# Optimization experiments

Hardware: AMD Instinct MI355X
Metric: run time of the kernel (lower is better)

Reference implementation:

```python
"""Two-layer hybrid decoder trunk (causal), interleaved token mixers.

Layer i uses token mixer (i mod 2):
  mixer 0: LongNet-style mixture of dilated sliding-window attentions. Three head
           groups with (window, dilation) = (128,1), (512,4), (2048,16). Keys are
           gathered by stride (sequence split by residue mod dilation), then a
           banded causal window of 128 sub-steps (plus self). The per-position
           outputs of the groups are mixed with weights s_g / sum_g s_g, where s_g
           is each group's softmax denominator.
  mixer 1: differential attention (two softmax maps per head, difference with a
           learned lambda, headwise RMSNorm, (1 - lambda_init) scaling).
Every layer: pre-RMSNorm -> mixer -> residual; pre-RMSNorm -> squared-ReLU MLP ->
residual; per-layer input embedding p[i] projected to D_MODEL, gated by a sigmoid
of the normalised residual, added to the residual. One final RMSNorm.
A single T5 relative-position bias table (32 causal log buckets x 16 columns) is
shared by all layers and added to every attention logit.

Inputs:  x (BATCH, SEQ, D_MODEL), p (DEPTH, BATCH, SEQ, 256), parameters.
Output:  (BATCH, SEQ, D_MODEL)
"""
import math
import jax, jax.numpy as jnp
from jax import lax

D_MODEL = 1024
BATCH = 2
SEQ = 8192
DEPTH = 2

PLE_DIM = 256
N_MIXERS = 2
HEAD_DIM = 64
BLOCK = 128
DIL_CONFIGS = ((128, 1), (512, 4), (2048, 16))
N_GROUPS_A = len(DIL_CONFIGS)
HEADS_A = D_MODEL // HEAD_DIM
HEADS_B = D_MODEL // (2 * HEAD_DIM)
D_FF = 4 * D_MODEL
N_BUCKETS = 32
MAX_DISTANCE = 2048
N_BIAS_HEADS = 16
EPS = 1e-6
N_LAYERS_A = (DEPTH + 1) // 2
N_LAYERS_B = DEPTH // 2


def rmsnorm(x, g):
    xf = x.astype(jnp.float32)
    y = xf * lax.rsqrt(jnp.mean(xf * xf, axis=-1, keepdims=True) + EPS)
    return (y * g.astype(jnp.float32)).astype(x.dtype)


def rel_bucket(dist):
    """T5 causal bucketing of distance (query pos - key pos), int32 >= 0."""
    n = jnp.maximum(dist, 0)
    max_exact = N_BUCKETS // 2
    nf = jnp.maximum(n, 1).astype(jnp.float32)
    large = max_exact + (jnp.log(nf / max_exact) / math.log(MAX_DISTANCE / max_exact)
                         * (N_BUCKETS - max_exact)).astype(jnp.int32)
    large = jnp.minimum(large, N_BUCKETS - 1)
    return jnp.where(n < max_exact, n, large)


def dilated_group_attention(q, k, v, window, dilation, rel_table):
    """q,k,v: (B,T,H,Dh). Query t attends to t, t-d, ..., t-window.
    Returns out (B,T,H,Dh) and log softmax denominator (B,T,H) in float32."""
    B, T, H, Dh = q.shape
    span = dilation * BLOCK
    Tp = -(-T // span) * span
    L = Tp // dilation
    nb = L // BLOCK
    sub_window = window // dilation

    def to_blocks(t):
        t = jnp.pad(t, ((0, 0), (0, Tp - T), (0, 0), (0, 0)))
        t = t.reshape(B, L, dilation, H, Dh).transpose(0, 2, 1, 3, 4)
        return t.reshape(B, dilation, nb, BLOCK, H, Dh)

    def with_prev(t):
        prev = jnp.pad(t, ((0, 0), (0, 0), (1, 0), (0, 0), (0, 0), (0, 0)))[:, :, :-1]
        return jnp.concatenate([prev, t], axis=3)

    qb = to_blocks(q)
    kw = with_prev(to_blocks(k))
    vw = with_prev(to_blocks(v))

    logits = jnp.einsum('bdnqhe,bdnkhe->bdnhqk', qb, kw,
                        preferred_element_type=jnp.float32) * (Dh ** -0.5)
    qi = jnp.arange(BLOCK)[:, None]
    kj = jnp.arange(2 * BLOCK)[None, :]
    sub_dist = qi + BLOCK - kj
    band = (sub_dist >= 0) & (sub_dist <= sub_window)
    not_first = (jnp.arange(nb) > 0)[:, None, None]
    valid = band[None] & (not_first | (kj >= BLOCK)[None])
    bias = rel_table[rel_bucket(sub_dist * dilation)]
    logits = logits + bias.transpose(2, 0, 1).astype(jnp.float32)[None, None, None]
    logits = jnp.where(valid[None, None, :, None], logits, -jnp.inf)
    lse = jax.nn.logsumexp(logits, axis=-1)
    probs = jnp.exp(logits - lse[..., None])
    out = jnp.einsum('bdnhqk,bdnkhe->bdnqhe', probs.astype(v.dtype), vw)

    out = out.reshape(B, dilation, L, H, Dh).transpose(0, 2, 1, 3, 4).reshape(B, Tp, H, Dh)[:, :T]
    lse = lse.transpose(0, 1, 2, 4, 3).reshape(B, dilation, L, H)
    lse = lse.transpose(0, 2, 1, 3).reshape(B, Tp, H)[:, :T]
    return out, lse


def dilated_mixture_attention(h, w_qkv, w_o, rel_table):
    """h: (B,T,D). One combined projection to 3 groups x (q,k,v) x 16 heads x 64."""
    B, T, _ = h.shape
    qkv = (h @ w_qkv).reshape(B, T, N_GROUPS_A, 3, HEADS_A, HEAD_DIM)
    outs, lses = [], []
    for g, (window, dilation) in enumerate(DIL_CONFIGS):
        o, l = dilated_group_attention(qkv[:, :, g, 0], qkv[:, :, g, 1], qkv[:, :, g, 2],
                                       window, dilation, rel_table)
        outs.append(o)
        lses.append(l)
    alpha = jax.nn.softmax(jnp.stack(lses, axis=0), axis=0)
    o = jnp.sum(alpha[..., None].astype(h.dtype) * jnp.stack(outs, axis=0), axis=0)
    return o.reshape(B, T, D_MODEL) @ w_o


def differential_attention(h, w_qkv, w_o, lq1, lk1, lq2, lk2, subln_g, rel_table, lambda_init):
    """h: (B,T,D). Causal Diff-Transformer attention, swept over 128-query blocks."""
    B, T, _ = h.shape
    q, k, v = jnp.split(h @ w_qkv, 3, axis=-1)
    q = q.reshape(B, T, HEADS_B, 2, HEAD_DIM)
    k = k.reshape(B, T, HEADS_B, 2, HEAD_DIM)
    v = v.reshape(B, T, HEADS_B, 2 * HEAD_DIM)
    lam = (jnp.exp(jnp.sum(lq1.astype(jnp.float32) * lk1.astype(jnp.float32)))
           - jnp.exp(jnp.sum(lq2.astype(jnp.float32) * lk2.astype(jnp.float32)))
           + lambda_init)
    nq = T // BLOCK
    qb = q.reshape(B, nq, BLOCK, HEADS_B, 2, HEAD_DIM).transpose(1, 0, 2, 3, 4, 5)
    starts = jnp.arange(nq, dtype=jnp.int32) * BLOCK
    kpos = jnp.arange(T, dtype=jnp.int32)
    table = rel_table.reshape(N_BUCKETS, HEADS_B, 2)
    scale = HEAD_DIM ** -0.5

    def one_block(args):
        qblk, start = args
        dist = (start + jnp.arange(BLOCK, dtype=jnp.int32))[:, None] - kpos[None, :]
        bias = table[rel_bucket(dist)].transpose(2, 3, 0, 1).astype(jnp.float32)
        logits = jnp.einsum('bqhje,bkhje->bhjqk', qblk, k,
                            preferred_element_type=jnp.float32) * scale + bias
        logits = jnp.where(dist >= 0, logits, -jnp.inf)
        probs = jax.nn.softmax(logits, axis=-1)
        attn = probs[:, :, 0] - lam * probs[:, :, 1]
        return jnp.einsum('bhqk,bkhe->bqhe', attn.astype(v.dtype), v)

    o = lax.map(one_block, (qb, starts))
    o = o.transpose(1, 0, 2, 3, 4).reshape(B, T, HEADS_B, 2 * HEAD_DIM)
    o = rmsnorm(o, subln_g) * (1.0 - lambda_init)
    return o.reshape(B, T, D_MODEL) @ w_o


def squared_relu_mlp(h, w1, w2):
    a = jax.nn.relu(h @ w1)
    return (a * a) @ w2


def setup_inputs(seed: int = 0) -> dict:
    key = jax.random.key(seed)
    ks = jax.random.split(key, 20)
    f32 = jnp.float32

    def w(k, shape, fan_in):
        return jax.random.normal(k, shape, f32) * fan_in ** -0.5

    def gain(k, shape):
        return 1.0 + 0.02 * jax.random.normal(k, shape, f32)

    return {
        "x": jax.random.normal(ks[0], (BATCH, SEQ, D_MODEL), f32),
        "p": jax.random.normal(ks[1], (DEPTH, BATCH, SEQ, PLE_DIM), f32),
        "rel_bias": 0.5 * jax.random.normal(ks[2], (N_BUCKETS, N_BIAS_HEADS), f32),
        "a_w_qkv": w(ks[3], (N_LAYERS_A, D_MODEL, N_GROUPS_A * 3 * HEADS_A * HEAD_DIM), D_MODEL),
        "a_w_o": w(ks[4], (N_LAYERS_A, D_MODEL, D_MODEL), D_MODEL),
        "b_w_qkv": w(ks[5], (N_LAYERS_B, D_MODEL, 3 * D_MODEL), D_MODEL),
        "b_w_o": w(ks[6], (N_LAYERS_B, D_MODEL, D_MODEL), D_MODEL),
        "b_lambda_q1": 0.1 * jax.random.normal(ks[7], (N_LAYERS_B, HEAD_DIM), f32),
        "b_lambda_k1": 0.1 * jax.random.normal(ks[8], (N_LAYERS_B, HEAD_DIM), f32),
        "b_lambda_q2": 0.1 * jax.random.normal(ks[9], (N_LAYERS_B, HEAD_DIM), f32),
        "b_lambda_k2": 0.1 * jax.random.normal(ks[10], (N_LAYERS_B, HEAD_DIM), f32),
        "b_subln": gain(ks[11], (N_LAYERS_B, 2 * HEAD_DIM)),
        "norm_mix": gain(ks[12], (DEPTH, D_MODEL)),
        "norm_mlp": gain(ks[13], (DEPTH, D_MODEL)),
        "w_ff1": w(ks[14], (DEPTH, D_MODEL, D_FF), D_MODEL),
        "w_ff2": w(ks[15], (DEPTH, D_FF, D_MODEL), D_FF),
        "norm_ple": gain(ks[16], (DEPTH, D_MODEL)),
        "w_ple_gate": w(ks[17], (DEPTH, D_MODEL, D_MODEL), D_MODEL),
        "w_ple_proj": w(ks[18], (DEPTH, PLE_DIM, D_MODEL), PLE_DIM),
        "final_norm": gain(ks[19], (D_MODEL,)),
    }


def reference(x, p, rel_bias, a_w_qkv, a_w_o, b_w_qkv, b_w_o, b_lambda_q1, b_lambda_k1,
              b_lambda_q2, b_lambda_k2, b_subln, norm_mix, norm_mlp, w_ff1, w_ff2,
              norm_ple, w_ple_gate, w_ple_proj, final_norm):
    h = x
    for i in range(DEPTH):
        hn = rmsnorm(h, norm_mix[i])
        j = i // N_MIXERS
        if i % N_MIXERS == 0:
            mix = dilated_mixture_attention(hn, a_w_qkv[j], a_w_o[j], rel_bias)
        else:
            lambda_init = 0.8 - 0.6 * math.exp(-0.3 * i)
            mix = differential_attention(hn, b_w_qkv[j], b_w_o[j], b_lambda_q1[j], b_lambda_k1[j],
                                         b_lambda_q2[j], b_lambda_k2[j], b_subln[j], rel_bias,
                                         lambda_init)
        h = h + mix
        h = h + squared_relu_mlp(rmsnorm(h, norm_mlp[i]), w_ff1[i], w_ff2[i])
        gate = jax.nn.sigmoid(rmsnorm(h, norm_ple[i]) @ w_ple_gate[i])
        h = h + gate * (p[i] @ w_ple_proj[i])
    return rmsnorm(h, final_norm)
```

## Files before the change

kernel.hip:

```cpp
#include <hip/hip_runtime.h>
#include <cstdio>
#include <cstdint>

constexpr int BATCH = 2, T = 8192, D = 1024, M = BATCH * T, FF = 4096, PLE = 256;
constexpr int NQKV_A = 9216, NQKV_B = 3072;
constexpr float EPS = 1e-6f;
constexpr float LOG2E = 1.4426950408889634f;
constexpr float C2 = 0.125f * LOG2E;
constexpr int NWAVES_C = 8;
constexpr int GBT_N = 2048;

typedef unsigned short bf16;
typedef short bf16x8 __attribute__((ext_vector_type(8)));
typedef float f32x4 __attribute__((ext_vector_type(4)));
typedef unsigned v4u __attribute__((ext_vector_type(4)));
typedef unsigned v2u __attribute__((ext_vector_type(2)));
#define LAS __attribute__((address_space(3)))
#define GAS __attribute__((address_space(1)))

constexpr size_t MiB = 1u << 20;
constexpr size_t WS_CTL = 0, CTL_ZERO_BYTES = 1 * MiB;
constexpr size_t WS_GBT = 1 * MiB;
constexpr size_t WS_SSQ = 1 * MiB + 256 * 1024;
constexpr size_t SSQ_STRIDE = 256 * 1024;
// ... 536 lines not shown
#undef ENDW
    int tidE = threadIdx.x; asm volatile("" : "+v"(tidE)); const int laneE = tidE & 63, r32E = laneE & 31, hiE = laneE >> 5;
    { auto rr = __builtin_amdgcn_permlane32_swap(__float_as_uint(l_reg), __float_as_uint(l_reg), false, false); l_reg = __uint_as_float(rr[0]) + __uint_as_float(rr[1]); }
    if constexpr (MODE == 0) {
        if (hiE == 0) wsf[32 + r32E] = l_reg; asm volatile("s_waitcnt lgkmcnt(0)" ::: "memory");
        float rli[16];
#pragma unroll
        for (int r = 0; r < 16; ++r) rli[r] = __builtin_amdgcn_rcpf(wsf[32 + crow(r, hiE)]);
        bf16h* Ow = U.O + (long)(q0 + wid * QBLK) * DM;
        ALDS unsigned short* stg = (ALDS unsigned short*)(shm + LDS_OST) + wid * 2048;
#pragma unroll
        for (int r = 0; r < 16; ++r) { const int orow = crow(r, hiE);
#pragma unroll
            for (int d0 = 0; d0 < 2; ++d0) stg[orow * 64 + d0 * 32 + r32E] = __builtin_bit_cast(unsigned short, (__bf16)(o[d0][r] * rli[r])); }
        asm volatile("s_waitcnt lgkmcnt(0)" ::: "memory");
#pragma unroll
        for (int i = 0; i < 4; ++i) { const int row = i * 8 + (laneE >> 3), ch = laneE & 7; const u32x4 v = *(const ALDS u32x4*)(stg + row * 64 + ch * 8); *(u32x4*)(Ow + (long)row * DM + ch * 8) = v; }
    } else {
        const int srow = q0 + wid * QBLK + r32E; const long tok = (long)U.tok0 + (long)srow * U.dil;
        float lse_g = mhat + __builtin_amdgcn_logf(l_reg);
        float ca = 0.f, cg = __builtin_amdgcn_rcpf(l_reg), lse_new = lse_g;
        if (U.g > 0) { const float la = U.LSEp[tok * 16]; const float Mx = __builtin_fmaxf(la, lse_g); const float wa = __builtin_amdgcn_exp2f(la - Mx), wg = __builtin_amdgcn_exp2f(lse_g - Mx);
            const float inv = __builtin_amdgcn_rcpf(wa + wg); ca = wa * inv; cg = wg * inv * cg; lse_new = Mx + __builtin_amdgcn_logf(wa + wg); }
        if (hiE == 0) { wsf[r32E] = ca; wsf[32 + r32E] = cg; U.LSEp[tok * 16] = lse_new; }
        asm volatile("s_waitcnt lgkmcnt(0)" ::: "memory");
        ALDS float* stg = (ALDS float*)(shm + LDS_OST) + wid * 2048;
#pragma unroll
        for (int r = 0; r < 16; ++r) { const int orow = crow(r, hiE); const float sc = wsf[32 + orow];
#pragma unroll
            for (int d0 = 0; d0 < 2; ++d0) stg[orow * 64 + d0 * 32 + r32E] = o[d0][r] * sc; }
        asm volatile("s_waitcnt lgkmcnt(0)" ::: "memory");
#pragma unroll
        for (int i = 0; i < 4; ++i) { const int row = i * 8 + (laneE >> 3), ch = laneE & 7;
            const f32x4 a0 = *(const ALDS f32x4*)(stg + row * 64 + ch * 8), a1 = *(const ALDS f32x4*)(stg + row * 64 + ch * 8 + 4);
            bf16h* mp = U.MIXp + ((long)U.tok0 + (long)(q0 + wid * QBLK + row) * U.dil) * DM + ch * 8;
            f32x4 r0 = a0, r1 = a1;
            if (U.g > 0) { const float car = wsf[row]; const u32x4 pv_ = *(const u32x4*)mp;
                r0[0] += car * bflo(pv_.x); r0[1] += car * bfhi(pv_.x); r0[2] += car * bflo(pv_.y); r0[3] += car * bfhi(pv_.y);
                r1[0] += car * bflo(pv_.z); r1[1] += car * bfhi(pv_.z); r1[2] += car * bflo(pv_.w); r1[3] += car * bfhi(pv_.w); }
            u32x4 w; w.x = cvtpk_s(r0[0], r0[1]); w.y = cvtpk_s(r0[2], r0[3]); w.z = cvtpk_s(r1[0], r1[1]); w.w = cvtpk_s(r1[2], r1[3]);
            *(u32x4*)mp = w; }
    }
    asm volatile("s_waitcnt lgkmcnt(0)\n\ts_barrier" ::: "memory");
#undef DMA_K
#undef DMA_V
#undef BIAS
#undef START
#undef RESC
#undef ROT
#undef NEARCHK
}
struct G2 { static constexpr int LDS_V = NSLOT * SLOTB, LDS_WS = LDS_V + NSLOT * 2 * SLOTB, LDS_OST = LDS_WS + NW * 64 * 4, LDS_TBL = LDS_OST + NW * 4096, NTBL = GUARD + 1856, LDS_END = LDS_TBL + NTBL * 4; };
static_assert(G2::LDS_END + G2::NTBL * 4 <= 131072, "attention (V128) LDS map (two tables)");
template <int THRL> __device__ __forceinline__ void attn_unit_v128(const UnitDesc& U, lds_ptr shm) {
    int tid_ = threadIdx.x; asm volatile("" : "+v"(tid_));
    const int tid = tid_, lane = tid & 63, r32 = lane & 31, hi = lane >> 5; const int wid = __builtin_amdgcn_readfirstlane(tid >> 6);
    const int q0 = U.q0;
    const bf16h* Qw = U.Q + (long)(q0 + wid * QBLK) * DM;
    const bf16h* Kh = U.K + (long)U.kt0 * KVBLK * DM; const bf16h* Vh = U.V + (long)U.kt0 * KVBLK * DM;
    const unsigned lds0 = (unsigned)(uintptr_t)shm;
    ALDS float* wsf = (ALDS float*)(shm + G2::LDS_WS) + wid * 64;
    const bf16h* ksrc = Kh + (long)lane * DM + wid * 8;
    const bf16h* vsrc = Vh + (long)(16 * (wid & 3) + (lane >> 2)) * DM + (wid >> 2) * 32 + (lane & 3) * 8;
    const unsigned kdst = lds0 + LDS_K + wid * 1024, vdst = lds0 + G2::LDS_V + wid * 1024;
#define DMA_K(t, slot) glds16(ksrc + (long)(t) * KVBLK * DM, (unsigned)__builtin_amdgcn_readfirstlane(kdst + (slot)))
#define DMA_V(t, slot) do { glds16(vsrc + (long)(t) * KVBLK * DM, (unsigned)__builtin_amdgcn_readfirstlane(vdst + 2 * (slot))); glds16(vsrc + (long)(t) * KVBLK * DM + 64, (unsigned)__builtin_amdgcn_readfirstlane(vdst + 2 * (slot) + 8192)); } while (0)
    const lds_cptr Kbase = shm + LDS_K; bf16x8 kf[8];
    const lds_cptr shm3 = (lds_cptr)shm; const lds_cptr kp0 = shm3 + LDS_K + hi * 1024 + r32 * 16; const lds_cptr vp0 = shm3 + G2::LDS_V + ((lane >> 4) & 1) * 32 + (lane & 3) * 8 + (4 * hi + ((lane & 15) >> 2)) * 64;
    const lds_cptr tb0 = shm3 + G2::LDS_TBL + U.tbl_off + 4 * (G2::NTBL - 1 - GUARD - ((q0 - KVBLK * U.kt0) + QBLK * wid + r32 - 4 * hi));
    const int NT = U.NT;
    DMA_K(0, 0); DMA_V(0, 0); DMA_K(1, SLOTB);
    bf16x8 qr[4];
#pragma unroll
    for (int d0 = 0; d0 < 4; ++d0) qr[d0] = *reinterpret_cast<const bf16x8*>(&Qw[(long)r32 * DM + d0 * 16 + hi * 8]);
    float mhat = 0.f, l_reg = 0.f; f32x16 o[4]; o[0] = f32x16{}; o[1] = f32x16{}; o[2] = f32x16{}; o[3] = f32x16{}; asm volatile("" : "+v"(o[0]), "+v"(o[1]), "+v"(o[2]), "+v"(o[3]));
    const int NT_far = U.NT_far; float cb = NT_far > 0 ? U.cfar : 0.f;
    const f32x16 zero16 = f32x16{};
#define BIAS(P0, P1, T0, T1, t) do { const ALDS float* tb_ = (const ALDS float*)(tb0 + 256 * (t)); \
    _Pragma("unroll") for (int r = 0; r < 16; ++r) T0[r] = tb_[(r & 3) + 8 * (r >> 2)]; \
    asm volatile("s_waitcnt lgkmcnt(0)" : "+v"(T0) :: "memory"); \
    _Pragma("unroll") for (int r = 0; r < 16; ++r) P0[r] += T0[r]; \
    _Pragma("unroll") for (int r = 0; r < 16; ++r) T0[r] = tb_[32 + (r & 3) + 8 * (r >> 2)]; \
    asm volatile("s_waitcnt lgkmcnt(0)" : "+v"(T0) :: "memory"); \
    _Pragma("unroll") for (int r = 0; r < 16; ++r) P1[r] += T0[r]; } while (0)
    bool resc = false;
#define START(P0, P1) do { const float rm = rowmax(P0, P1); resc = false; \
    { const float dl = rm < -1e30f ? 0.f : rm + cb; mhat = fadd_s(mhat, dl); const float mr = mhat - cb; \
      _Pragma("unroll") for (int r = 0; r < 16; ++r) { P0[r] = fsub_s(P0[r], mr); P1[r] = fsub_s(P1[r], mr); } } \
    _Pragma("unroll") for (int r = 0; r < 16; ++r) P0[r] = __builtin_amdgcn_exp2f(P0[r]); } while (0)
#define RESC() do { if (resc) { asm volatile("s_waitcnt lgkmcnt(0)" ::: "memory"); \
      _Pragma("unroll") for (int d_ = 0; d_ < 4; ++d_) _Pragma("unroll") for (int r = 0; r < 16; ++r) o[d_][r] *= wsf[crow(r, hi)]; } } while (0)
    f32x16 pA0, pA1, pB0, pB1;
    int sl_prev = 0, sl_cur = 0, sl_next = SLOTB;
#define ROT() do { sl_prev = sl_cur; sl_cur = sl_next; sl_next = (sl_next == (NSLOT - 1) * SLOTB) ? 0 : sl_next + SLOTB; } while (0)
#define NEARCHK(tn) do { if ((tn) == NT_far) cb = 0.f; } while (0)
    DMA_K(2, 2 * SLOTB);
    WAIT_BAR(4);
    { f32x16 z0 = f32x16{}; asm volatile("" : "+v"(z0)); qkt(pA0, pA1, Kbase, qr, z0, r32, hi); } asm volatile("s_nop 15\n\ts_nop 7" : "+v"(pA0), "+v"(pA1)); if (NT_far == 0) BIAS(pA0, pA1, pB0, pB1, 0);
    START(pA0, pA1);
    _Pragma("unroll") for (int r = 0; r < 16; ++r) pA1[r] = __builtin_amdgcn_exp2f(pA1[r]);
    WAIT_BAR(0);
    DMA_K(3, 0); DMA_V(1, SLOTB);
    ROT(); NEARCHK(1);
    kload8(kf, kp0 + sl_cur);
    WAIT_BAR(3);
    s16x4 vlo[8], vhi[8]; u32x4 pw0, pw1, pw2, pw3;
#define PKW(P, B) cvtpk_s(P[B], P[B + 1])
#define PAF(k) __builtin_bit_cast(bf16x8, pw##k)
#define VFR(i) (bf16x8){vlo[i][0], vlo[i][1], vlo[i][2], vlo[i][3], vhi[i][0], vhi[i][1], vhi[i][2], vhi[i][3]}
#define PIN(x) asm volatile("" : "+v"(x))
#define MX3(a, b, c) __builtin_fmaxf(__builtin_fmaxf((a), (b)), (c))
#define GAPA(MF, A0, A1, A2, A3, W0, W1, PW) do { MF; sacc += A0; sacc += A1; sacc += A2; sacc += A3; PIN(sacc); W0; W1; PIN(PW); SBAR(); } while (0)
#define EX(v) __builtin_amdgcn_exp2f(v)
#define GAPB(MF, X, B) do { MF; X[B] = EX(X[B]); X[B + 1] = EX(X[B + 1]); X[B + 2] = EX(X[B + 2]); X[B + 3] = EX(X[B + 3]); PIN(X); SBAR(); } while (0)
#define VRD(i) do { vlo[i] = vtr(vp_ + (((i) >> 2) * 4096 + ((i) & 3) * 1024)); vhi[i] = vtr(vp_ + (((i) >> 2) * 4096 + ((i) & 3) * 1024 + 512)); } while (0)
#define VRD2(i) do { vlo[i] = vtr(vp_ + ((((i) >> 2) + 2) * 4096 + ((i) & 3) * 1024)); vhi[i] = vtr(vp_ + ((((i) >> 2) + 2) * 4096 + ((i) & 3) * 1024 + 512)); } while (0)
#define GAPB2(MF, X, B) do { MF; X[B] = EX(X[B] - mref_); X[B + 1] = EX(X[B + 1] - mref_); PIN(X); SBAR(); } while (0)
#define KRD(G, j) do { if (G) { kload2(kf, kp0 + sl_next, j); SBAR(); } } while (0)
#define STEP(C0, C1, P0, P1, t, GK, GV, GL) do { SBAR(); \
    const lds_cptr vp_ = vp0 + 2 * sl_prev; \
    VRD(0); SBAR(); float sacc = (P0[0] + P0[1]); \
    GAPA(C0 = __builtin_amdgcn_mfma_f32_32x32x16_bf16(kf[0], qr[0], zero16, 0, 0, 0); PIN(kf[0]); PIN(qr[0]), P0[2], P0[3], P0[4], P0[5],     pw0[0] = PKW(P0, 0), pw0[1] = PKW(P0, 2), pw0); \
    VRD(4); SBAR(); GAPA(C1 = __builtin_amdgcn_mfma_f32_32x32x16_bf16(kf[1], qr[0], zero16, 0, 0, 0); PIN(kf[1]); PIN(qr[0]), P0[6], P0[7], P0[8], P0[9],     pw0[2] = PKW(P0, 4), pw0[3] = PKW(P0, 6), pw0); \
    VRD(1); SBAR(); GAPA(C0 = __builtin_amdgcn_mfma_f32_32x32x16_bf16(kf[2], qr[1], C0, 0, 0, 0),   P0[10], P0[11], P0[12], P0[13], pw1[0] = PKW(P0, 8), pw1[1] = PKW(P0, 10), pw1); \
    VRD(5); SBAR(); GAPA(C1 = __builtin_amdgcn_mfma_f32_32x32x16_bf16(kf[3], qr[1], C1, 0, 0, 0),   P0[14], P0[15], P1[0], P1[1],   pw1[2] = PKW(P0, 12), pw1[3] = PKW(P0, 14), pw1); \
    GAPA(C0 = __builtin_amdgcn_mfma_f32_32x32x16_bf16(kf[4], qr[2], C0, 0, 0, 0),   P1[2], P1[3], P1[4], P1[5],     pw2[0] = PKW(P1, 0), pw2[1] = PKW(P1, 2), pw2); \
    GAPA(C1 = __builtin_amdgcn_mfma_f32_32x32x16_bf16(kf[5], qr[2], C1, 0, 0, 0),   P1[6], P1[7], P1[8], P1[9],     pw2[2] = PKW(P1, 4), pw2[3] = PKW(P1, 6), pw2); \
    GAPA(C0 = __builtin_amdgcn_mfma_f32_32x32x16_bf16(kf[6], qr[3], C0, 0, 0, 0),   P1[10], P1[11], P1[12], P1[13], pw3[0] = PKW(P1, 8), pw3[1] = PKW(P1, 10), pw3); \
    GAPA(C1 = __builtin_amdgcn_mfma_f32_32x32x16_bf16(kf[7], qr[3], C1, 0, 0, 0),   P1[14], P1[15], 0.f, 0.f,       pw3[2] = PKW(P1, 12), pw3[3] = PKW(P1, 14), pw3); \
    l_reg += sacc; \
    if (GK) { DMA_K((t) + 3, sl_cur); } if (GV) { DMA_V((t) + 1, sl_next); } \
    if ((t) >= NT_far) BIAS(C0, C1, P0, P1, t); \
    { float a = MX3(C0[0], C0[1], C1[0]), b = MX3(C0[2], C0[3], C1[1]); a = MX3(a, C1[2], C1[3]); \
      _Pragma("unroll") for (int r = 4; r < 16; r += 4) { a = MX3(a, C0[r], C0[r + 1]); b = MX3(b, C0[r + 2], C0[r + 3]); a = MX3(a, C1[r], C1[r + 1]); b = MX3(b, C1[r + 2], C1[r + 3]); } \
      float rm = __builtin_fmaxf(a, b); { auto rr = __builtin_amdgcn_permlane32_swap(__float_as_uint(rm), __float_as_uint(rm), false, false); rm = __builtin_fmaxf(__uint_as_float(rr[0]), __uint_as_float(rr[1])); } \
      rm -= (mhat - cb); resc = false; \
      if (__builtin_expect(__any(rm > (float)THRL), 0)) { const float dl = __builtin_fmaxf(rm, 0.f); mhat += dl; \
        const float f = __builtin_amdgcn_exp2f(-dl); l_reg *= f; if (hi == 0) wsf[r32] = f; resc = true; } } \
    const float mref_ = mhat - cb; \
    SBAR(); \
    VRD(2); VRD(6); SBAR(); \
    GAPB2(o[0] = __builtin_amdgcn_mfma_f32_32x32x16_bf16(PAF(0), VFR(0), o[0], 0, 0, 0), C0, 0); VRD(3); SBAR(); \
    GAPB2(o[1] = __builtin_amdgcn_mfma_f32_32x32x16_bf16(PAF(0), VFR(4), o[1], 0, 0, 0), C0, 2); VRD(7); SBAR(); \
    KRD(GL, 0); GAPB2(o[0] = __builtin_amdgcn_mfma_f32_32x32x16_bf16(PAF(1), VFR(1), o[0], 0, 0, 0), C0, 4); VRD2(0); VRD2(1); SBAR(); \
    KRD(GL, 1); GAPB2(o[1] = __builtin_amdgcn_mfma_f32_32x32x16_bf16(PAF(1), VFR(5), o[1], 0, 0, 0), C0, 6); VRD2(4); VRD2(5); SBAR(); \
    KRD(GL, 2); GAPB2(o[0] = __builtin_amdgcn_mfma_f32_32x32x16_bf16(PAF(2), VFR(2), o[0], 0, 0, 0), C0, 8); VRD2(2); SBAR(); \
    KRD(GL, 3); GAPB2(o[1] = __builtin_amdgcn_mfma_f32_32x32x16_bf16(PAF(2), VFR(6), o[1], 0, 0, 0), C0, 10); VRD2(6); SBAR(); \
    GAPB2(o[0] = __builtin_amdgcn_mfma_f32_32x32x16_bf16(PAF(3), VFR(3), o[0], 0, 0, 0), C0, 12); VRD2(3); SBAR(); \
    GAPB2(o[1] = __builtin_amdgcn_mfma_f32_32x32x16_bf16(PAF(3), VFR(7), o[1], 0, 0, 0), C0, 14); VRD2(7); SBAR(); \
    GAPB2(o[2] = __builtin_amdgcn_mfma_f32_32x32x16_bf16(PAF(0), VFR(0), o[2], 0, 0, 0), C1, 0); \
    GAPB2(o[3] = __builtin_amdgcn_mfma_f32_32x32x16_bf16(PAF(0), VFR(4), o[3], 0, 0, 0), C1, 2); \
    GAPB2(o[2] = __builtin_amdgcn_mfma_f32_32x32x16_bf16(PAF(1), VFR(1), o[2], 0, 0, 0), C1, 4); \
    GAPB2(o[3] = __builtin_amdgcn_mfma_f32_32x32x16_bf16(PAF(1), VFR(5), o[3], 0, 0, 0), C1, 6); \
    GAPB2(o[2] = __builtin_amdgcn_mfma_f32_32x32x16_bf16(PAF(2), VFR(2), o[2], 0, 0, 0), C1, 8); \
    GAPB2(o[3] = __builtin_amdgcn_mfma_f32_32x32x16_bf16(PAF(2), VFR(6), o[3], 0, 0, 0), C1, 10); \
    GAPB2(o[2] = __builtin_amdgcn_mfma_f32_32x32x16_bf16(PAF(3), VFR(3), o[2], 0, 0, 0), C1, 12); \
    GAPB2(o[3] = __builtin_amdgcn_mfma_f32_32x32x16_bf16(PAF(3), VFR(7), o[3], 0, 0, 0), C1, 14); \
    } while (0)
    int t = 1;
    for (; t + 5 < NT; t += 2) {
        STEP(pB0, pB1, pA0, pA1, t, true, true, true);     WAIT_BAR(3); RESC(); ROT(); NEARCHK(t + 1);
        STEP(pA0, pA1, pB0, pB1, t + 1, true, true, true); WAIT_BAR(3); RESC(); ROT(); NEARCHK(t + 2);
    }
#define ENDW(tt) do { if ((tt) + 3 < NT) { WAIT_BAR(3); } else if ((tt) + 2 < NT) { WAIT_BAR(2); } else { WAIT_BAR(0); } } while (0)
    for (; t + 1 < NT; t += 2) {
        STEP(pB0, pB1, pA0, pA1, t, (t + 3 < NT), (t + 1 < NT), (t + 1 < NT));         ENDW(t);     RESC(); ROT(); NEARCHK(t + 1);
        STEP(pA0, pA1, pB0, pB1, t + 1, (t + 4 < NT), (t + 2 < NT), (t + 2 < NT));     ENDW(t + 1); RESC(); ROT(); NEARCHK(t + 2);
    }
    STEP(pB0, pB1, pA0, pA1, NT - 1, false, false, false); RESC();
    { float sacc = pB0[0] + pB0[1]; _Pragma("unroll") for (int r = 2; r < 16; ++r) sacc += pB0[r]; _Pragma("unroll") for (int r = 0; r < 16; ++r) sacc += pB1[r]; l_reg += sacc;
      pw0 = (u32x4){PKW(pB0, 0), PKW(pB0, 2), PKW(pB0, 4), PKW(pB0, 6)}; pw1 = (u32x4){PKW(pB0, 8), PKW(pB0, 10), PKW(pB0, 12), PKW(pB0, 14)}; pw2 = (u32x4){PKW(pB1, 0), PKW(pB1, 2), PKW(pB1, 4), PKW(pB1, 6)}; pw3 = (u32x4){PKW(pB1, 8), PKW(pB1, 10), PKW(pB1, 12), PKW(pB1, 14)};
      int tidD = threadIdx.x; asm volatile("" : "+v"(tidD)); const int laneD = tidD & 63;
      const int vb0 = (int)(lds0 + G2::LDS_V) + ((laneD >> 4) & 1) * 32 + (laneD & 3) * 8 + (4 * (laneD >> 5) + ((laneD & 15) >> 2)) * 64;
      SBAR(); pv(o, vb0 + 2 * sl_cur, PAF(0), PAF(1), PAF(2), PAF(3)); pv(o + 2, vb0 + 2 * sl_cur + 8192, PAF(0), PAF(1), PAF(2), PAF(3)); }
#undef PKW
#undef PAF
#undef VFR
#undef PIN
#undef MX3
#undef GAPA
#undef GAPB
#undef GAPB2
#undef VRD2
#undef EX
#undef VRD
#undef KRD
#undef STEP
#undef ENDW
    int tidE = threadIdx.x; asm volatile("" : "+v"(tidE)); const int laneE = tidE & 63, r32E = laneE & 31, hiE = laneE >> 5;
    { auto rr = __builtin_amdgcn_permlane32_swap(__float_as_uint(l_reg), __float_as_uint(l_reg), false, false); l_reg = __uint_as_float(rr[0]) + __uint_as_float(rr[1]); }
    {
        if (hiE == 0) wsf[32 + r32E] = l_reg; asm volatile("s_waitcnt lgkmcnt(0)" ::: "memory");
        float rli[16];
#pragma unroll
        for (int r = 0; r < 16; ++r) rli[r] = __builtin_amdgcn_rcpf(wsf[32 + crow(r, hiE)]);
        ALDS unsigned short* stg = (ALDS unsigned short*)(shm + G2::LDS_OST) + wid * 2048;
        if (!U.comb) {
            bf16h* Ow = U.O + (long)(q0 + wid * QBLK) * DM;
#pragma unroll
            for (int pss = 0; pss < 2; ++pss) {
#pragma unroll
                for (int r = 0; r < 16; ++r) { const int orow = crow(r, hiE);
#pragma unroll
                    for (int d0 = 0; d0 < 2; ++d0) stg[orow * 64 + d0 * 32 + r32E] = __builtin_bit_cast(unsigned short, (__bf16)(o[2 * pss + d0][r] * rli[r])); }
                asm volatile("s_waitcnt lgkmcnt(0)" ::: "memory");
#pragma unroll
                for (int i = 0; i < 4; ++i) { const int row = i * 8 + (laneE >> 3), ch = laneE & 7; const u32x4 v = *(const ALDS u32x4*)(stg + row * 64 + ch * 8); *(u32x4*)(Ow + (long)row * DM + 64 * pss + ch * 8) = v; }
                asm volatile("s_waitcnt lgkmcnt(0)" ::: "memory");
            }
        } else {
            bf16h* Oc = U.O + (long)(q0 + wid * QBLK) * DM;
            const float LAMBDA_INIT = 0.8f - 0.6f * 0.7408182206817179f;
            float lam; { float d1 = AIN(7)[laneE] * AIN(8)[laneE], d2 = AIN(9)[laneE] * AIN(10)[laneE]; d1 = wave_sum(d1); d2 = wave_sum(d2); lam = __expf(d1) - __expf(d2) + LAMBDA_INIT; }
            const float* subln = AIN(11);
            float dv[2][4][8]; float ssq[4] = {0.f, 0.f, 0.f, 0.f};
#pragma unroll
            for (int pss = 0; pss < 2; ++pss) {
                unsigned long long ga[4][2];
#pragma unroll
                for (int i = 0; i < 4; ++i) { const int row = i * 8 + (laneE >> 3), ch = laneE & 7; const unsigned long long* gp = (const unsigned long long*)(Oc + (long)row * DM + 64 * pss + ch * 8);
                    ga[i][0] = __hip_atomic_load(gp, __ATOMIC_RELAXED, __HIP_MEMORY_SCOPE_AGENT); ga[i][1] = __hip_atomic_load(gp + 1, __ATOMIC_RELAXED, __HIP_MEMORY_SCOPE_AGENT); }
#pragma unroll
                for (int r = 0; r < 16; ++r) { const int orow = crow(r, hiE);
#pragma unroll
                    for (int d0 = 0; d0 < 2; ++d0) stg[orow * 64 + d0 * 32 + r32E] = __builtin_bit_cast(unsigned short, (__bf16)(o[2 * pss + d0][r] * rli[r])); }
                asm volatile("s_waitcnt lgkmcnt(0)" ::: "memory");
#pragma unroll
                for (int i = 0; i < 4; ++i) { const int row = i * 8 + (laneE >> 3), ch = laneE & 7; const u32x4 v1 = *(const ALDS u32x4*)(stg + row * 64 + ch * 8);
                    const unsigned long long g0 = ga[i][0], g1 = ga[i][1];
                    const unsigned a0w = (unsigned)g0, a1w = (unsigned)(g0 >> 32), a2w = (unsigned)g1, a3w = (unsigned)(g1 >> 32);
                    dv[pss][i][0] = bflo(a0w) - lam * bflo(v1.x); dv[pss][i][1] = bfhi(a0w) - lam * bfhi(v1.x); dv[pss][i][2] = bflo(a1w) - lam * bflo(v1.y); dv[pss][i][3] = bfhi(a1w) - lam * bfhi(v1.y);
                    dv[pss][i][4] = bflo(a2w) - lam * bflo(v1.z); dv[pss][i][5] = bfhi(a2w) - lam * bfhi(v1.z); dv[pss][i][6] = bflo(a3w) - lam * bflo(v1.w); dv[pss][i][7] = bfhi(a3w) - lam * bfhi(v1.w);
#pragma unroll
                    for (int e = 0; e < 8; ++e) ssq[i] += dv[pss][i][e] * dv[pss][i][e]; }
                asm volatile("s_waitcnt lgkmcnt(0)" ::: "memory");
            }
#pragma unroll
            for (int i = 0; i < 4; ++i) { float sv = ssq[i]; sv += __shfl_xor(sv, 1); sv += __shfl_xor(sv, 2); sv += __shfl_xor(sv, 4); ssq[i] = (1.0f - LAMBDA_INIT) / sqrtf(sv * (1.0f / 128.0f) + EPS); }
#pragma unroll
            for (int pss = 0; pss < 2; ++pss) { const int ch = laneE & 7;
                const f32x4 ga = *(const f32x4*)(subln + 64 * pss + ch * 8), gb = *(const f32x4*)(subln + 64 * pss + ch * 8 + 4);
#pragma unroll
                for (int i = 0; i < 4; ++i) { const int row = i * 8 + (laneE >> 3); const float rr = ssq[i];
                    u32x4 w; w.x = cvtpk_s(dv[pss][i][0] * rr * ga[0], dv[pss][i][1] * rr * ga[1]); w.y = cvtpk_s(dv[pss][i][2] * rr * ga[2], dv[pss][i][3] * rr * ga[3]);
                    w.z = cvtpk_s(dv[pss][i][4] * rr * gb[0], dv[pss][i][5] * rr * gb[1]); w.w = cvtpk_s(dv[pss][i][6] * rr * gb[2], dv[pss][i][7] * rr * gb[3]);
                    *(u32x4*)(Oc + (long)row * DM + 64 * pss + ch * 8) = w; } }
        }
    }
    asm volatile("s_waitcnt lgkmcnt(0)\n\ts_barrier" ::: "memory");
#undef DMA_K
#undef DMA_V
#undef BIAS
#undef START
#undef RESC
#undef ROT
#undef NEARCHK
}
template <int MODE> __device__ __forceinline__ void build_table(lds_ptr shm, const float* gbt, int col, int dil) {
    ALDS float* tbl = (ALDS float*)(shm + Geo<MODE>::LDS_TBL);
    for (int i = threadIdx.x; i < Geo<MODE>::NTBL; i += NW * 64) { const int dist = i - GUARD; float v = MASKV;
        if (MODE == 0) { if (dist >= 0) v = gbt[col * GBT_N + (dist < GBT_N ? dist : GBT_N - 1)]; }
        else { if (dist >= 0 && dist <= 128) { const int dd = dist * dil; v = gbt[col * GBT_N + (dd < GBT_N ? dd : GBT_N - 1)]; } }
        tbl[i] = v; }
    asm volatile("s_waitcnt vmcnt(0) lgkmcnt(0)\n\ts_barrier" ::: "memory");
}
__device__ __forceinline__ void build_table_v128(lds_ptr shm, const float* gbt, int col, int off) {
    ALDS float* tbl = (ALDS float*)(shm + G2::LDS_TBL + off);
    for (int i = threadIdx.x; i < G2::NTBL; i += NW * 64) { const int dist = i - GUARD; tbl[G2::NTBL - 1 - i] = dist >= 0 ? gbt[col * GBT_N + (dist < GBT_N ? dist : GBT_N - 1)] : MASKV; }
    asm volatile("s_waitcnt vmcnt(0) lgkmcnt(0)\n\ts_barrier" ::: "memory");
}
#undef SBAR
#undef WAIT_BAR
}


typedef GAS unsigned gu32;
constexpr int CW_FIN = 16384;
constexpr int CW_BAR = 4096;
#define XB_TMO      128
#define XB_XCNT(j)  (256  + 64 * (j))
#define XB_XSUB(j)  (1280 + 64 * (j))
#define XB_XGEN(j)  (2304 + 64 * (j))
#define XB_TOP      3328
#define XB_TOPGEN   3392
#define XCD_BAR_WORDS 3456
#define XB_SPIN_CAP (1u << 18)
__device__ __forceinline__ unsigned xb_ld(unsigned* p)              { return __hip_atomic_load(p, __ATOMIC_RELAXED, __HIP_MEMORY_SCOPE_AGENT); }
__device__ __forceinline__ unsigned xb_add(unsigned* p, unsigned v) { return __hip_atomic_fetch_add(p, v, __ATOMIC_RELAXED, __HIP_MEMORY_SCOPE_AGENT); }
__device__ __forceinline__ unsigned xb_xcc_id() { return (unsigned)__builtin_amdgcn_s_getreg((3 << 11) | 20) & 0xFu; }
#define XB_SPIN(cond, bar) do { unsigned _sp = 0; while (cond) { __builtin_amdgcn_s_sleep(1); \
    if ((++_sp & 255u) == 0u) { if (xb_ld(&(bar)[XB_TMO])) break; if (_sp > XB_SPIN_CAP) { atomicAdd(&(bar)[XB_TMO], 1u); break; } } } } while (0)
struct XcdBarrier { unsigned* bar; unsigned x; volatile LAS unsigned* st; };
__device__ __forceinline__ XcdBarrier xcd_barrier_post(unsigned* bar, volatile LAS unsigned* st) {
    XcdBarrier b; b.bar = bar; b.x = xb_xcc_id(); b.st = st;
    if (threadIdx.x == 0) (void)xb_add(&bar[XB_XCNT(b.x)], 1u);
    return b;
}
__device__ __forceinline__ void xcd_barrier_complete(unsigned* bar, unsigned x, unsigned& nloc, unsigned& nx) {
    const unsigned G = gridDim.x * gridDim.y * gridDim.z;
    unsigned sum, cnt, mine, sp = 0u;
    for (;;) {
        sum = 0u; cnt = 0u; mine = 0u;
// ... 426 lines not shown
            if (sd == 0) mref = logit;
            float d = logit - mref;
            if (__any(d > 16.0f)) { const float dl = d > 0.f ? d : 0.f; mref += dl; d -= dl; const float f = __builtin_amdgcn_exp2f(-dl); l *= f;
#pragma unroll
                for (int e = 0; e < 32; ++e) o[e] *= f; }
            const float p = __builtin_amdgcn_exp2f(d);
            l += p;
            const LAS unsigned* vp = (const LAS unsigned*)(vbase - sd * PITCH);
#pragma unroll
            for (int j = 0; j < 16; ++j) { const unsigned w = vp[j]; o[2 * j] += p * bflo(w); o[2 * j + 1] += p * bfhi(w); }
        }
        const size_t tok = (size_t)tok0 + (size_t)sq * dil;
        float lse_g = mref + __builtin_amdgcn_logf(l);
        float ca = 0.f, cg = 1.0f / l, lse_new = lse_g;
        float* lsep = (float*)(ws + WS_LSE) + tok * 16 + h;
        if (g > 0) { const float la = *lsep; const float Mx = fmaxf(la, lse_g); const float wa = __builtin_amdgcn_exp2f(la - Mx), wg = __builtin_amdgcn_exp2f(lse_g - Mx);
            const float inv = 1.0f / (wa + wg); ca = wa * inv; cg = wg * inv * cg; lse_new = Mx + __builtin_amdgcn_logf(wa + wg); }
        bf16* mp = (bf16*)(ws + WS_MIX) + tok * D + h * 64 + hf * 32;
#pragma unroll
        for (int j = 0; j < 4; ++j) {
            float v[8];
#pragma unroll
            for (int e = 0; e < 8; ++e) v[e] = o[8 * j + e] * cg;
            if (g > 0) { const v4u pv_ = *(const v4u*)(mp + 8 * j);
                v[0] += ca * bflo(pv_.x); v[1] += ca * bfhi(pv_.x); v[2] += ca * bflo(pv_.y); v[3] += ca * bfhi(pv_.y);
                v[4] += ca * bflo(pv_.z); v[5] += ca * bfhi(pv_.z); v[6] += ca * bflo(pv_.w); v[7] += ca * bfhi(pv_.w); }
            v4u w; w.x = pk2(v[0], v[1]); w.y = pk2(v[2], v[3]); w.z = pk2(v[4], v[5]); w.w = pk2(v[6], v[7]);
            *(v4u*)(mp + 8 * j) = w;
        }
        if (hf == 0) *lsep = lse_new;
    }
    __syncthreads();
}
__device__ __forceinline__ void phase_attn_diff(const Frame& F, const Args& a) {
    unsigned char* ws = AWS; att::lds_ptr shm = (att::lds_ptr)F.lds;
    const int G8 = F.vcu >> 3, sidx = F.vcu & 7;
    { const int VH = 2 * G8; const int h = (VH >> 2) & 7, j = (VH >> 1) & 1; att::build_table<0>(shm, (const float*)(ws + WS_GBT), h * 2 + j, 1); }
#pragma unroll 1
    for (int it = 0; it < 8; ++it) {
        const int VH = 2 * G8 + (it >> 2); const int b = VH >> 5, h = (VH >> 2) & 7, j = (VH >> 1) & 1, c = VH & 1;
        const int i = it & 3; const int qb = i == 0 ? sidx : i == 1 ? 15 - sidx : i == 2 ? 16 + sidx : 31 - sidx;
        att::UnitDesc U;
        const size_t rb = (size_t)b * T * D;
        U.Q = (const att::bf16h*)(ws + WS_QB) + rb + h * 128 + j * 64; U.K = (const att::bf16h*)(ws + WS_KB) + rb + h * 128 + j * 64; U.V = (const att::bf16h*)(ws + WS_VB) + rb + h * 128 + c * 64;
        U.q0 = qb * 256; U.kt0 = 0; U.NT = 4 * qb + 4;
        U.NT_far = U.q0 >= 1576 ? (U.q0 - 1576) / 64 + 1 : 0; U.cfar = ((const float*)(ws + WS_GBT))[(h * 2 + j) * GBT_N + GBT_N - 1];
        U.tbl_off = 0; U.comb = 0;
        U.O = (att::bf16h*)(ws + (j == 0 ? WS_MIX : WS_XA)) + rb + h * 128 + c * 64;
        U.MIXp = nullptr; U.LSEp = nullptr; U.tok0 = 0; U.dil = 1; U.g = 0;
        att::attn_unit<0, 8>(U, shm);
    }
}

__device__ __forceinline__ void phase_attn_diff_v128(const Frame& F) {
    unsigned char* ws = AWS; att::lds_ptr shm = (att::lds_ptr)F.lds;
    const int BH = F.vcu >> 4, sidx = F.vcu & 15; const int b = BH >> 3, h = BH & 7;
    const float* gbt = (const float*)(ws + WS_GBT);
    att::build_table_v128(shm, gbt, h * 2 + 0, 0); att::build_table_v128(shm, gbt, h * 2 + 1, att::G2::NTBL * 4);
#pragma unroll 1
    for (int i = 0; i < 4; ++i) {
        const int j = i & 1; const int qb = (i >> 1) == 0 ? sidx : 31 - sidx;
        att::UnitDesc U;
        const size_t rb = (size_t)b * T * D;
        U.Q = (const att::bf16h*)(ws + WS_QB) + rb + h * 128 + j * 64; U.K = (const att::bf16h*)(ws + WS_KB) + rb + h * 128 + j * 64; U.V = (const att::bf16h*)(ws + WS_VB) + rb + h * 128;
        U.q0 = qb * 256; U.kt0 = 0; U.NT = 4 * qb + 4;
        U.NT_far = U.q0 >= 1576 ? (U.q0 - 1576) / 64 + 1 : 0; U.cfar = gbt[(h * 2 + j) * GBT_N + GBT_N - 1]; U.tbl_off = j * att::G2::NTBL * 4;
        U.O = (att::bf16h*)(ws + WS_MIX) + rb + h * 128; U.comb = j;
        U.MIXp = nullptr; U.LSEp = nullptr; U.tok0 = 0; U.dil = 1; U.g = 0;
        att::attn_unit_v128<8>(U, shm);
    }
}

__global__ void __launch_bounds__(NWAVES * 64, 2) mk_fwd(Args args) {
    extern __shared__ __attribute__((aligned(16))) unsigned char lds[];
    Frame F;
    F.lds = (LAS unsigned char*)lds;
    F.tid = 0; F.lane = 0; F.wave = __builtin_amdgcn_readfirstlane((int)threadIdx.x >> 6);
    F.G = gridDim.x; { const int bx = blockIdx.x; F.vcu = (F.G % 8 == 0) ? (bx % 8) * (F.G / 8) + bx / 8 : bx; }
    if (F.G != pg8::GRID) return;
    const int lo = args.ph_lo, hi = args.ph_hi;
#define IN(k) (lo <= (k) && (k) < hi)
    for (int u = threadIdx.x; u < (LDS_BYTES - LDSCTL_OFF) / 4; u += NWAVES * 64) ((LAS unsigned*)(F.lds + LDSCTL_OFF))[u] = 0u;
    __syncthreads();
    XcdBarrier bar; bar.bar = nullptr; bar.x = 0; bar.st = nullptr;
    if (hi - lo > 1) bar = xcd_barrier_post((unsigned*)(AWS + WS_CTL) + CW_BAR, (volatile LAS unsigned*)(F.lds + MISC_OFF) + 8);
#define SEAM(k) do { if (IN(k) && IN((k) + 1)) xcd_barrier(bar); } while (0)
    unsigned char* ws = AWS;
    const bf16* XA = (const bf16*)(ws + WS_XA);
#define HB_A ((bf16*)(ws + WS_XA))
#define HB_B ((bf16*)AOUT)
#define ssqp(i) ((float*)(ws + WS_SSQ + (size_t)(i) * SSQ_STRIDE))
    if (IN(PH_PRO)) phase_prologue(F, args);
    SEAM(PH_PRO);
#define QKV_A_GEMM_ROWMAJOR(g, DIL) { \
        pg8::Gemm gm{XA, (const bf16*)(ws + WS_WA_QKV) + (size_t)(g) * 3072 * D}; \
        pg8::EpiRowScale E{(bf16*)(ws + WS_QB), D, ssqp(0), DIL, 1, (size_t)M * D, C2, 0, 0}; \
        pg8::gemm_phase<pg8::EpiRowScale, true, M, NQKV_B, D, D, D, DIL, 1>(F.lds, gm, E); }
#define QKV_A_GEMM(g, DIL) { \
        { pg8::Gemm gm{XA, (const bf16*)(ws + WS_WA_QKV) + (size_t)(g) * 3072 * D}; \
          pg8::EpiRowScale E{(bf16*)(ws + WS_QK), D, ssqp(0), DIL, 1, (size_t)M * D, C2, 0, 1};     \
          pg8::gemm_phase<pg8::EpiRowScale, true, M, 2048, D, D, D, DIL, 1>(F.lds, gm, E); } \
        { pg8::Gemm gm{(const bf16*)(ws + WS_WA_QKV) + ((size_t)(g) * 3072 + 2048) * D, XA}; \
          pg8::EpiVT E{(bf16*)(ws + WS_VT), M, ssqp(0), DIL}; \
          pg8::gemm_phase<pg8::EpiVT, true, D, M, D, D, D, 1, DIL>(F.lds, gm, E); } }
#pragma unroll 1
    for (int g = 0; g < 3; ++g) {
        if (IN(PH_QKV_A0 + 2 * g)) { if (g == 0) QKV_A_GEMM(0, 1) else if (g == 1) QKV_A_GEMM(1, 4) else QKV_A_GEMM(2, 16) }
        SEAM(PH_QKV_A0 + 2 * g);
        if (IN(PH_ATT_A0 + 2 * g)) { if (g == 0) phase_attn_dil<0>(F); else if (g == 1) phase_attn_dil<1>(F); else phase_attn_dil<2>(F); }
        SEAM(PH_ATT_A0 + 2 * g);
    }
#define LAYER_TAIL(li, pb) \
    if (IN(pb)) {         \
        pg8::Gemm gm{(const bf16*)(ws + WS_MIX), (const bf16*)(ws + ((li) == 0 ? WS_WA_O : WS_WB_O))}; \
        pg8::EpiRes<false, false> E{(li) == 0 ? HB_A : HB_B, HB_A, ssqp(1 + 3 * (li)), nullptr, nullptr, nullptr, nullptr, nullptr};     \
        pg8::gemm_phase<pg8::EpiRes<false, false>, false, M, D, D, D, D, 1, 1>(F.lds, gm, E); \
    } \
    SEAM(pb); \
    if (IN((pb) + 1)) {     \
        pg8::Gemm gm{HB_A, (const bf16*)(ws + WS_W1 + (li) * 8 * MiB)}; \
        pg8::EpiRowScale E{(bf16*)(ws + WS_H), FF, ssqp(1 + 3 * (li)), 1, 0, 0, 1.0f, 1, 0}; \
        pg8::gemm_phase<pg8::EpiRowScale, true, M, FF, D, D, D, 1, 1>(F.lds, gm, E); \
    } \
    SEAM((pb) + 1); \
// ... 55 lines not shown
```

Baseline: 1.590 ms.

## Skip online-softmax max tracking in V128 differential attention with overflow fallback

Adds a no-max-subtraction variant of the V128 differential attention unit. It drops the per-tile row-max reduction, the rescale checks and the reference subtraction before exp2, and applies the far-bias constant as a single scale when the far region ends. After the unit finishes it checks whether the row sums or outputs overflowed or became invalid. If they did, it sets an LDS flag and the phase reruns the affected units (and the paired second map) with the original max-tracking path. This removes per-tile VALU and cross-lane work, but it relies on the logits staying small enough for an fp32 exp without a shift, and it adds a barrier-synchronised check plus a costly recompute whenever that fails.

```diff
diff --git a/kernel.hip b/kernel.hip
--- a/kernel.hip
+++ b/kernel.hip
@@ -612,7 +612,7 @@
 }
 struct G2 { static constexpr int LDS_V = NSLOT * SLOTB, LDS_WS = LDS_V + NSLOT * 2 * SLOTB, LDS_OST = LDS_WS + NW * 64 * 4, LDS_TBL = LDS_OST + NW * 4096, NTBL = GUARD + 1856, LDS_END = LDS_TBL + NTBL * 4; };
 static_assert(G2::LDS_END + G2::NTBL * 4 <= 131072, "attention (V128) LDS map (two tables)");
-template <int THRL> __device__ __forceinline__ void attn_unit_v128(const UnitDesc& U, lds_ptr shm) {
+template <int THRL, bool NS> __device__ __forceinline__ bool attn_unit_v128(const UnitDesc& U, lds_ptr shm) {
     int tid_ = threadIdx.x; asm volatile("" : "+v"(tid_));
     const int tid = tid_, lane = tid & 63, r32 = lane & 31, hi = lane >> 5; const int wid = __builtin_amdgcn_readfirstlane(tid >> 6);
     const int q0 = U.q0;
@@ -634,7 +634,9 @@
 #pragma unroll
     for (int d0 = 0; d0 < 4; ++d0) qr[d0] = *reinterpret_cast<const bf16x8*>(&Qw[(long)r32 * DM + d0 * 16 + hi * 8]);
     float mhat = 0.f, l_reg = 0.f; f32x16 o[4]; o[0] = f32x16{}; o[1] = f32x16{}; o[2] = f32x16{}; o[3] = f32x16{}; asm volatile("" : "+v"(o[0]), "+v"(o[1]), "+v"(o[2]), "+v"(o[3]));
-    const int NT_far = U.NT_far; float cb = NT_far > 0 ? U.cfar : 0.f;
+    const int NT_far = U.NT_far; float cb = (!NS && NT_far > 0) ? U.cfar : 0.f;
+#define NSFLAG ((ALDS unsigned*)(shm + G2::LDS_END + G2::NTBL * 4))
+    if constexpr (NS) { if (tid == 0) *NSFLAG = 0u; }
     const f32x16 zero16 = f32x16{};
 #define BIAS(P0, P1, T0, T1, t) do { const ALDS float* tb_ = (const ALDS float*)(tb0 + 256 * (t)); \
     _Pragma("unroll") for (int r = 0; r < 16; ++r) T0[r] = tb_[(r & 3) + 8 * (r >> 2)]; \
@@ -644,8 +646,8 @@
     asm volatile("s_waitcnt lgkmcnt(0)" : "+v"(T0) :: "memory"); \
     _Pragma("unroll") for (int r = 0; r < 16; ++r) P1[r] += T0[r]; } while (0)
     bool resc = false;
-#define START(P0, P1) do { const float rm = rowmax(P0, P1); resc = false; \
-    { const float dl = rm < -1e30f ? 0.f : rm + cb; mhat = fadd_s(mhat, dl); const float mr = mhat - cb; \
+#define START(P0, P1) do { resc = false; \
+    if constexpr (!NS) { const float rm = rowmax(P0, P1); const float dl = rm < -1e30f ? 0.f : rm + cb; mhat = fadd_s(mhat, dl); const float mr = mhat - cb; \
       _Pragma("unroll") for (int r = 0; r < 16; ++r) { P0[r] = fsub_s(P0[r], mr); P1[r] = fsub_s(P1[r], mr); } } \
     _Pragma("unroll") for (int r = 0; r < 16; ++r) P0[r] = __builtin_amdgcn_exp2f(P0[r]); } while (0)
 #define RESC() do { if (resc) { asm volatile("s_waitcnt lgkmcnt(0)" ::: "memory"); \
@@ -654,9 +656,11 @@
     int sl_prev = 0, sl_cur = 0, sl_next = SLOTB;
 #define ROT() do { sl_prev = sl_cur; sl_cur = sl_next; sl_next = (sl_next == (NSLOT - 1) * SLOTB) ? 0 : sl_next + SLOTB; } while (0)
 #define NEARCHK(tn) do { if ((tn) == NT_far) cb = 0.f; } while (0)
+#define FARSC(tt) do { if constexpr (NS) { if (NT_far > 0 && (tt) == NT_far) { const float Ffar = __builtin_amdgcn_exp2f(U.cfar); l_reg *= Ffar; \
+      _Pragma("unroll") for (int d_ = 0; d_ < 4; ++d_) _Pragma("unroll") for (int r = 0; r < 16; ++r) o[d_][r] *= Ffar; } } } while (0)
     DMA_K(2, 2 * SLOTB);
     WAIT_BAR(4);
-    { f32x16 z0 = f32x16{}; asm volatile("" : "+v"(z0)); qkt(pA0, pA1, Kbase, qr, z0, r32, hi); } asm volatile("s_nop 15\n\ts_nop 7" : "+v"(pA0), "+v"(pA1)); if (NT_far == 0) BIAS(pA0, pA1, pB0, pB1, 0);
+    { f32x16 z0; { float zz = 0.f; asm volatile("" : "+v"(zz)); _Pragma("unroll") for (int r = 0; r < 16; ++r) z0[r] = zz; }     qkt(pA0, pA1, Kbase, qr, z0, r32, hi); } asm volatile("s_nop 15\n\ts_nop 7" : "+v"(pA0), "+v"(pA1)); if (NT_far == 0) BIAS(pA0, pA1, pB0, pB1, 0);
     START(pA0, pA1);
     _Pragma("unroll") for (int r = 0; r < 16; ++r) pA1[r] = __builtin_amdgcn_exp2f(pA1[r]);
     WAIT_BAR(0);
@@ -675,7 +679,7 @@
 #define GAPB(MF, X, B) do { MF; X[B] = EX(X[B]); X[B + 1] = EX(X[B + 1]); X[B + 2] = EX(X[B + 2]); X[B + 3] = EX(X[B + 3]); PIN(X); SBAR(); } while (0)
 #define VRD(i) do { vlo[i] = vtr(vp_ + (((i) >> 2) * 4096 + ((i) & 3) * 1024)); vhi[i] = vtr(vp_ + (((i) >> 2) * 4096 + ((i) & 3) * 1024 + 512)); } while (0)
 #define VRD2(i) do { vlo[i] = vtr(vp_ + ((((i) >> 2) + 2) * 4096 + ((i) & 3) * 1024)); vhi[i] = vtr(vp_ + ((((i) >> 2) + 2) * 4096 + ((i) & 3) * 1024 + 512)); } while (0)
-#define GAPB2(MF, X, B) do { MF; X[B] = EX(X[B] - mref_); X[B + 1] = EX(X[B + 1] - mref_); PIN(X); SBAR(); } while (0)
+#define GAPB2(MF, X, B) do { MF; if constexpr (NS) { X[B] = EX(X[B]); X[B + 1] = EX(X[B + 1]); } else { X[B] = EX(X[B] - mref_); X[B + 1] = EX(X[B + 1] - mref_); } PIN(X); SBAR(); } while (0)
 #define KRD(G, j) do { if (G) { kload2(kf, kp0 + sl_next, j); SBAR(); } } while (0)
 #define STEP(C0, C1, P0, P1, t, GK, GV, GL) do { SBAR(); \
     const lds_cptr vp_ = vp0 + 2 * sl_prev; \
@@ -691,13 +695,14 @@
     l_reg += sacc; \
     if (GK) { DMA_K((t) + 3, sl_cur); } if (GV) { DMA_V((t) + 1, sl_next); } \
     if ((t) >= NT_far) BIAS(C0, C1, P0, P1, t); \
-    { float a = MX3(C0[0], C0[1], C1[0]), b = MX3(C0[2], C0[3], C1[1]); a = MX3(a, C1[2], C1[3]); \
+    resc = false; \
+    if constexpr (!NS) { float a = MX3(C0[0], C0[1], C1[0]), b = MX3(C0[2], C0[3], C1[1]); a = MX3(a, C1[2], C1[3]); \
       _Pragma("unroll") for (int r = 4; r < 16; r += 4) { a = MX3(a, C0[r], C0[r + 1]); b = MX3(b, C0[r + 2], C0[r + 3]); a = MX3(a, C1[r], C1[r + 1]); b = MX3(b, C1[r + 2], C1[r + 3]); } \
       float rm = __builtin_fmaxf(a, b); { auto rr = __builtin_amdgcn_permlane32_swap(__float_as_uint(rm), __float_as_uint(rm), false, false); rm = __builtin_fmaxf(__uint_as_float(rr[0]), __uint_as_float(rr[1])); } \
       rm -= (mhat - cb); resc = false; \
       if (__builtin_expect(__any(rm > (float)THRL), 0)) { const float dl = __builtin_fmaxf(rm, 0.f); mhat += dl; \
         const float f = __builtin_amdgcn_exp2f(-dl); l_reg *= f; if (hi == 0) wsf[r32] = f; resc = true; } } \
-    const float mref_ = mhat - cb; \
+    const float mref_ = mhat - cb; (void)mref_; \
     SBAR(); \
     VRD(2); VRD(6); SBAR(); \
     GAPB2(o[0] = __builtin_amdgcn_mfma_f32_32x32x16_bf16(PAF(0), VFR(0), o[0], 0, 0, 0), C0, 0); VRD(3); SBAR(); \
@@ -719,13 +724,13 @@
     } while (0)
     int t = 1;
     for (; t + 5 < NT; t += 2) {
-        STEP(pB0, pB1, pA0, pA1, t, true, true, true);     WAIT_BAR(3); RESC(); ROT(); NEARCHK(t + 1);
-        STEP(pA0, pA1, pB0, pB1, t + 1, true, true, true); WAIT_BAR(3); RESC(); ROT(); NEARCHK(t + 2);
+        STEP(pB0, pB1, pA0, pA1, t, true, true, true);     WAIT_BAR(3); RESC(); FARSC(t);     ROT(); NEARCHK(t + 1);
+        STEP(pA0, pA1, pB0, pB1, t + 1, true, true, true); WAIT_BAR(3); RESC(); FARSC(t + 1); ROT(); NEARCHK(t + 2);
     }
 #define ENDW(tt) do { if ((tt) + 3 < NT) { WAIT_BAR(3); } else if ((tt) + 2 < NT) { WAIT_BAR(2); } else { WAIT_BAR(0); } } while (0)
     for (; t + 1 < NT; t += 2) {
-        STEP(pB0, pB1, pA0, pA1, t, (t + 3 < NT), (t + 1 < NT), (t + 1 < NT));         ENDW(t);     RESC(); ROT(); NEARCHK(t + 1);
-        STEP(pA0, pA1, pB0, pB1, t + 1, (t + 4 < NT), (t + 2 < NT), (t + 2 < NT));     ENDW(t + 1); RESC(); ROT(); NEARCHK(t + 2);
+        STEP(pB0, pB1, pA0, pA1, t, (t + 3 < NT), (t + 1 < NT), (t + 1 < NT));         ENDW(t);     RESC(); FARSC(t);     ROT(); NEARCHK(t + 1);
+        STEP(pA0, pA1, pB0, pB1, t + 1, (t + 4 < NT), (t + 2 < NT), (t + 2 < NT));     ENDW(t + 1); RESC(); FARSC(t + 1); ROT(); NEARCHK(t + 2);
     }
     STEP(pB0, pB1, pA0, pA1, NT - 1, false, false, false); RESC();
     { float sacc = pB0[0] + pB0[1]; _Pragma("unroll") for (int r = 2; r < 16; ++r) sacc += pB0[r]; _Pragma("unroll") for (int r = 0; r < 16; ++r) sacc += pB1[r]; l_reg += sacc;
@@ -746,9 +751,23 @@
 #undef VRD
 #undef KRD
 #undef STEP
+#undef FARSC
 #undef ENDW
     int tidE = threadIdx.x; asm volatile("" : "+v"(tidE)); const int laneE = tidE & 63, r32E = laneE & 31, hiE = laneE >> 5;
     { auto rr = __builtin_amdgcn_permlane32_swap(__float_as_uint(l_reg), __float_as_uint(l_reg), false, false); l_reg = __uint_as_float(rr[0]) + __uint_as_float(rr[1]); }
+    if constexpr (NS) {
+        float om = 0.f;
+#pragma unroll
+        for (int d_ = 0; d_ < 4; ++d_)
+#pragma unroll
+            for (int r = 0; r < 16; ++r) om = __builtin_fmaxf(om, __builtin_fabsf(o[d_][r]));
+        const bool okl = (l_reg > 0.f) && (l_reg < 1.2676506e30f) && (om < 3.0e38f);
+        if (__any(!okl) && laneE == 0) *NSFLAG = 1u;
+        asm volatile("s_waitcnt lgkmcnt(0)\n\ts_barrier" ::: "memory");
+        const unsigned bad = *NSFLAG;
+        asm volatile("s_waitcnt lgkmcnt(0)\n\ts_barrier" ::: "memory");
+        if (bad) return true;
+    }
     {
         if (hiE == 0) wsf[32 + r32E] = l_reg; asm volatile("s_waitcnt lgkmcnt(0)" ::: "memory");
         float rli[16];
@@ -808,6 +827,8 @@
         }
     }
     asm volatile("s_waitcnt lgkmcnt(0)\n\ts_barrier" ::: "memory");
+    return false;
+#undef NSFLAG
 #undef DMA_K
 #undef DMA_V
 #undef BIAS
@@ -1340,24 +1361,37 @@
     }
 }
 
+#define V128_UNIT_DESC(i) \
+        const int j = (i) & 1; const int qb = ((i) >> 1) == 0 ? sidx : 31 - sidx; \
+        att::UnitDesc U; \
+        const size_t rb = (size_t)b * T * D; \
+        U.Q = (const att::bf16h*)(ws + WS_QB) + rb + h * 128 + j * 64; U.K = (const att::bf16h*)(ws + WS_KB) + rb + h * 128 + j * 64; U.V = (const att::bf16h*)(ws + WS_VB) + rb + h * 128; \
+        U.q0 = qb * 256; U.kt0 = 0; U.NT = 4 * qb + 4; \
+        U.NT_far = U.q0 >= 1576 ? (U.q0 - 1576) / 64 + 1 : 0; U.cfar = gbt[(h * 2 + j) * GBT_N + GBT_N - 1]; U.tbl_off = j * att::G2::NTBL * 4; \
+        U.O = (att::bf16h*)(ws + WS_MIX) + rb + h * 128; U.comb = j; \
+        U.MIXp = nullptr; U.LSEp = nullptr; U.tok0 = 0; U.dil = 1; U.g = 0;
 __device__ __forceinline__ void phase_attn_diff_v128(const Frame& F) {
     unsigned char* ws = AWS; att::lds_ptr shm = (att::lds_ptr)F.lds;
     const int BH = F.vcu >> 4, sidx = F.vcu & 15; const int b = BH >> 3, h = BH & 7;
     const float* gbt = (const float*)(ws + WS_GBT);
     att::build_table_v128(shm, gbt, h * 2 + 0, 0); att::build_table_v128(shm, gbt, h * 2 + 1, att::G2::NTBL * 4);
+    unsigned redo = 0u;
 #pragma unroll 1
     for (int i = 0; i < 4; ++i) {
-        const int j = i & 1; const int qb = (i >> 1) == 0 ? sidx : 31 - sidx;
-        att::UnitDesc U;
-        const size_t rb = (size_t)b * T * D;
-        U.Q = (const att::bf16h*)(ws + WS_QB) + rb + h * 128 + j * 64; U.K = (const att::bf16h*)(ws + WS_KB) + rb + h * 128 + j * 64; U.V = (const att::bf16h*)(ws + WS_VB) + rb + h * 128;
-        U.q0 = qb * 256; U.kt0 = 0; U.NT = 4 * qb + 4;
-        U.NT_far = U.q0 >= 1576 ? (U.q0 - 1576) / 64 + 1 : 0; U.cfar = gbt[(h * 2 + j) * GBT_N + GBT_N - 1]; U.tbl_off = j * att::G2::NTBL * 4;
-        U.O = (att::bf16h*)(ws + WS_MIX) + rb + h * 128; U.comb = j;
-        U.MIXp = nullptr; U.LSEp = nullptr; U.tok0 = 0; U.dil = 1; U.g = 0;
-        att::attn_unit_v128<8>(U, shm);
-    }
-}
+        if ((i & 1) && ((redo >> (i - 1)) & 1u)) { redo |= 1u << i; continue; }
+        V128_UNIT_DESC(i)
+        if (att::attn_unit_v128<8, true>(U, shm)) redo |= 1u << i;
+    }
+    if (redo) {
+#pragma unroll 1
+        for (int i = 0; i < 4; ++i) {
+            if (!((redo >> i) & 1u)) continue;
+            V128_UNIT_DESC(i)
+            (void)att::attn_unit_v128<8, false>(U, shm);
+        }
+    }
+}
+#undef V128_UNIT_DESC
 
 __global__ void __launch_bounds__(NWAVES * 64, 2) mk_fwd(Args args) {
     extern __shared__ __attribute__((aligned(16))) unsigned char lds[];
```

Result: faster. 1.549 ms (-2.6%).
